# Performance work log

Measured on AMD Instinct MI355X. Metric: run time of the kernel, lower is better.

## Reference

```python
"""Two-layer bidirectional hybrid encoder trunk (Griffin-style parallel merge).

Each layer (macaron layout, pre-RMSNorm, adaLN conditioning from c):
  x += 1/2 * gate0 * SwiGLU(mod0(RMSNorm(x)))
  h  = mod1(RMSNorm(x)); one combined input projection -> [q | k | v | lru_x | lru_gate | merge gates]
       A: bidirectional RG-LRU (centred width-4 depthwise conv, forward + backward scans, GeLU gate)
       B: grouped-query attention, per-head RMS q/k norm, 2-D axial rotary over the token grid,
          bidirectional, swept in 128-query blocks
       y = W_out( sigmoid(g_A) * W_A(A) + sigmoid(g_B) * W_B(B) )
  x += gate1 * y
  x += 1/2 * gate2 * SwiGLU(mod2(RMSNorm(x)))
final RMSNorm.

Inputs: x (BATCH, SEQ, D_MODEL) f32, c (BATCH, D_MODEL) f32, per-layer weights stacked on a leading DEPTH axis.
Output: (BATCH, SEQ, D_MODEL).
"""
import jax, jax.numpy as jnp
from jax import lax

D_MODEL = 1024
BATCH = 8
SEQ = 4096
DEPTH = 2

HEAD_DIM = 128
N_Q_HEADS = 8
N_KV_HEADS = 2
GROUP = N_Q_HEADS // N_KV_HEADS
ATTN_WIDTH = N_Q_HEADS * HEAD_DIM
KV_WIDTH = N_KV_HEADS * HEAD_DIM
Q_BLOCK = 128
ROPE_THETA = 10000.0
ROPE_AXIS_DIM = HEAD_DIM // 2
GRID_W = 64
LRU_WIDTH = D_MODEL
LRU_BLOCKS = 8
LRU_BLOCK_W = LRU_WIDTH // LRU_BLOCKS
LRU_C = 8.0
CONV_WIDTH = 4
CONV_PAD_LEFT = 2
N_DIR = 2
D_FF = 2816
FFN_RES = 0.5
N_MOD = 9
EPS = 1e-6
SPLITS = [ATTN_WIDTH,
          ATTN_WIDTH + KV_WIDTH,
          ATTN_WIDTH + 2 * KV_WIDTH,
          ATTN_WIDTH + 2 * KV_WIDTH + LRU_WIDTH,
          ATTN_WIDTH + 2 * KV_WIDTH + 2 * LRU_WIDTH]
IN_COLS = ATTN_WIDTH + 2 * KV_WIDTH + 2 * LRU_WIDTH + 2 * D_MODEL


def _rmsnorm(x, g):
    xf = x.astype(jnp.float32)
    y = xf * lax.rsqrt(jnp.mean(xf * xf, axis=-1, keepdims=True) + EPS) * g.astype(jnp.float32)
    return y.astype(x.dtype)


def _modulate(h, shift, scale):
    return h * (1 + scale[:, None, :]) + shift[:, None, :]


def _swiglu(h, w_up, w_down):
    gate, up = jnp.split(h @ w_up, 2, axis=-1)
    return (jax.nn.silu(gate) * up) @ w_down


def _axial_rope_tables(S):
    rows = S // GRID_W
    row_ids = jnp.broadcast_to(jnp.arange(rows, dtype=jnp.float32)[:, None], (rows, GRID_W)).reshape(S)
    col_ids = jnp.broadcast_to(jnp.arange(GRID_W, dtype=jnp.float32)[None, :], (rows, GRID_W)).reshape(S)
    inv_freq = ROPE_THETA ** (-jnp.arange(0, ROPE_AXIS_DIM, 2, dtype=jnp.float32) / ROPE_AXIS_DIM)
    ang = jnp.concatenate([row_ids[:, None] * inv_freq, col_ids[:, None] * inv_freq], axis=-1)
    return jnp.cos(ang), jnp.sin(ang)


def _apply_rope(x, cos, sin):
    B, S, H, Dh = x.shape
    xp = x.astype(jnp.float32).reshape(B, S, H, Dh // 2, 2)
    x0, x1 = xp[..., 0], xp[..., 1]
    c = cos[None, :, None, :]
    s = sin[None, :, None, :]
    out = jnp.stack([x0 * c - x1 * s, x0 * s + x1 * c], axis=-1).reshape(B, S, H, Dh)
    return out.astype(x.dtype)


def _grid_attention(q, k, v, q_g, k_g):
    B, S = q.shape[0], q.shape[1]
    cos, sin = _axial_rope_tables(S)
    q = _apply_rope(_rmsnorm(q, q_g), cos, sin)
    k = _apply_rope(_rmsnorm(k, k_g), cos, sin)
    n_blk = S // Q_BLOCK
    qb = q.reshape(B, n_blk, Q_BLOCK, N_KV_HEADS, GROUP, HEAD_DIM).transpose(1, 0, 2, 3, 4, 5)
    scale = HEAD_DIM ** -0.5

    def one_block(qblk):
        s = jnp.einsum('bqkgd,bskd->bkgqs', qblk, k).astype(jnp.float32) * scale
        p = jax.nn.softmax(s, axis=-1).astype(v.dtype)
        return jnp.einsum('bkgqs,bskd->bqkgd', p, v)

    o = lax.map(one_block, qb)
    return o.transpose(1, 0, 2, 3, 4, 5).reshape(B, S, ATTN_WIDTH)


def _centred_dwconv(x, w, b):
    rhs = w[:, None, :].astype(x.dtype)
    y = lax.conv_general_dilated(x, rhs, window_strides=(1,),
                                 padding=[(CONV_PAD_LEFT, CONV_WIDTH - 1 - CONV_PAD_LEFT)],
                                 dimension_numbers=('NWC', 'WIO', 'NWC'),
                                 feature_group_count=LRU_WIDTH)
    return y + b


def _rg_lru(x, w_a, b_a, w_x, b_x, lam, reverse):
    B, S, W = x.shape
    xb = x.reshape(B, S, LRU_BLOCKS, LRU_BLOCK_W)
    r = jax.nn.sigmoid(jnp.einsum('bshi,hij->bshj', xb, w_a.astype(jnp.float32)) + b_a).reshape(B, S, W)
    i = jax.nn.sigmoid(jnp.einsum('bshi,hij->bshj', xb, w_x.astype(jnp.float32)) + b_x).reshape(B, S, W)
    log_a = -LRU_C * r * jax.nn.softplus(-lam.astype(jnp.float32))
    a = jnp.exp(log_a)
    u = jnp.sqrt(-jnp.expm1(2.0 * log_a)) * (i * x)

    def combine(e1, e2):
        a1, b1 = e1
        a2, b2 = e2
        return a1 * a2, a2 * b1 + b2

    _, h = lax.associative_scan(combine, (a, u), axis=1, reverse=reverse)
    return h


def _token_mixers(h, w_in, q_g, k_g, conv_w, conv_b, wa, ba, wx, bx, lam, w_attn_o, w_lru_o, w_out):
    B, S, _ = h.shape
    proj = h @ w_in
    q, k, v, lx, lg, gates = jnp.split(proj, SPLITS, axis=-1)
    attn = _grid_attention(q.reshape(B, S, N_Q_HEADS, HEAD_DIM),
                           k.reshape(B, S, N_KV_HEADS, HEAD_DIM),
                           v.reshape(B, S, N_KV_HEADS, HEAD_DIM), q_g, k_g)
    xc = _centred_dwconv(lx, conv_w, conv_b).astype(jnp.float32)
    h_lru = (_rg_lru(xc, wa[0], ba[0], wx[0], bx[0], lam[0], False)
             + _rg_lru(xc, wa[1], ba[1], wx[1], bx[1], lam[1], True))
    lru = h_lru.astype(h.dtype) * jax.nn.gelu(lg)
    g_attn, g_lru = jnp.split(jax.nn.sigmoid(gates), 2, axis=-1)
    merged = g_attn * (attn @ w_attn_o) + g_lru * (lru @ w_lru_o)
    return merged @ w_out


def setup_inputs(seed: int = 0) -> dict:
    key = jax.random.key(seed)
    ks = jax.random.split(key, 24)
    f32 = jnp.float32

    def nrm(k, shape, scale):
        return jax.random.normal(k, shape, f32) * scale

    a0 = jax.random.uniform(ks[17], (DEPTH, N_DIR, LRU_WIDTH), f32, 0.9, 0.999)
    return {
        "x": nrm(ks[0], (BATCH, SEQ, D_MODEL), 1.0),
        "c": nrm(ks[1], (BATCH, D_MODEL), 1.0),
        "ada_w": nrm(ks[2], (DEPTH, D_MODEL, N_MOD * D_MODEL), 0.5 * D_MODEL ** -0.5),
        "ada_b": nrm(ks[3], (DEPTH, N_MOD * D_MODEL), 0.02),
        "norm_g": 1.0 + nrm(ks[4], (DEPTH, 3, D_MODEL), 0.05),
        "ffn1_up": nrm(ks[5], (DEPTH, D_MODEL, 2 * D_FF), D_MODEL ** -0.5),
        "ffn1_down": nrm(ks[6], (DEPTH, D_FF, D_MODEL), D_FF ** -0.5),
        "w_in": nrm(ks[7], (DEPTH, D_MODEL, IN_COLS), D_MODEL ** -0.5),
        "q_norm_g": 1.0 + nrm(ks[8], (DEPTH, HEAD_DIM), 0.05),
        "k_norm_g": 1.0 + nrm(ks[9], (DEPTH, HEAD_DIM), 0.05),
        "conv_w": nrm(ks[10], (DEPTH, CONV_WIDTH, LRU_WIDTH), CONV_WIDTH ** -0.5),
        "conv_b": nrm(ks[11], (DEPTH, LRU_WIDTH), 0.02),
        "lru_wa": nrm(ks[12], (DEPTH, N_DIR, LRU_BLOCKS, LRU_BLOCK_W, LRU_BLOCK_W), LRU_BLOCK_W ** -0.5),
        "lru_ba": nrm(ks[13], (DEPTH, N_DIR, LRU_BLOCKS, LRU_BLOCK_W), 0.1),
        "lru_wx": nrm(ks[14], (DEPTH, N_DIR, LRU_BLOCKS, LRU_BLOCK_W, LRU_BLOCK_W), LRU_BLOCK_W ** -0.5),
        "lru_bx": nrm(ks[15], (DEPTH, N_DIR, LRU_BLOCKS, LRU_BLOCK_W), 0.1),
        "lru_lambda": jnp.log(a0) - jnp.log1p(-a0),
        "w_attn_o": nrm(ks[16], (DEPTH, ATTN_WIDTH, D_MODEL), ATTN_WIDTH ** -0.5),
        "w_lru_o": nrm(ks[18], (DEPTH, LRU_WIDTH, D_MODEL), LRU_WIDTH ** -0.5),
        "w_out": nrm(ks[19], (DEPTH, D_MODEL, D_MODEL), D_MODEL ** -0.5),
        "ffn2_up": nrm(ks[20], (DEPTH, D_MODEL, 2 * D_FF), D_MODEL ** -0.5),
        "ffn2_down": nrm(ks[21], (DEPTH, D_FF, D_MODEL), D_FF ** -0.5),
        "final_g": 1.0 + nrm(ks[22], (D_MODEL,), 0.05),
    }


def reference(x, c, ada_w, ada_b, norm_g, ffn1_up, ffn1_down, w_in, q_norm_g, k_norm_g,
              conv_w, conv_b, lru_wa, lru_ba, lru_wx, lru_bx, lru_lambda,
              w_attn_o, w_lru_o, w_out, ffn2_up, ffn2_down, final_g):
    B = x.shape[0]
    c_act = jax.nn.silu(c)
    for l in range(DEPTH):
        mod = (c_act @ ada_w[l] + ada_b[l]).reshape(B, N_MOD, D_MODEL)
        h = _modulate(_rmsnorm(x, norm_g[l, 0]), mod[:, 0], mod[:, 1])
        x = x + FFN_RES * mod[:, 2][:, None, :] * _swiglu(h, ffn1_up[l], ffn1_down[l])
        h = _modulate(_rmsnorm(x, norm_g[l, 1]), mod[:, 3], mod[:, 4])
        y = _token_mixers(h, w_in[l], q_norm_g[l], k_norm_g[l], conv_w[l], conv_b[l],
                          lru_wa[l], lru_ba[l], lru_wx[l], lru_bx[l], lru_lambda[l],
                          w_attn_o[l], w_lru_o[l], w_out[l])
        x = x + mod[:, 5][:, None, :] * y
        h = _modulate(_rmsnorm(x, norm_g[l, 2]), mod[:, 6], mod[:, 7])
        x = x + FFN_RES * mod[:, 8][:, None, :] * _swiglu(h, ffn2_up[l], ffn2_down[l])
    return _rmsnorm(x, final_g)
```

## Files before the change

### kernel.hip

```cpp
#include <hip/hip_runtime.h>
#include <hip/hip_bf16.h>
#include <hip/hip_cooperative_groups.h>
#include <cstdio>
#include <cstdint>
namespace cg = cooperative_groups;
#ifndef MK_ONE_LAUNCH
#define MK_ONE_LAUNCH 1
#endif
__device__ __forceinline__ int opaque_tid() { int t = threadIdx.x; asm volatile("" : "+v"(t)); return t; }
#define LAS __attribute__((address_space(3)))
#define PROBE 0
#define XB_TMO      128
#define XB_XCNT(j)  (256  + 64 * (j))
#define XB_XSUB(j)  (1280 + 64 * (j))
#define XB_XGEN(j)  (2304 + 64 * (j))
#define XB_TOP      3328
#define XB_TOPGEN   3392
#define XCD_BAR_WORDS 3456
#define XB_SPIN_CAP (1u << 18)

__device__ __forceinline__ unsigned xb_ld(unsigned* p)              { return __hip_atomic_load(p, __ATOMIC_RELAXED, __HIP_MEMORY_SCOPE_AGENT); }
__device__ __forceinline__ unsigned xb_add(unsigned* p, unsigned v) { return __hip_atomic_fetch_add(p, v, __ATOMIC_RELAXED, __HIP_MEMORY_SCOPE_AGENT); }
__device__ __forceinline__ unsigned xb_xcc_id() { return (unsigned)__builtin_amdgcn_s_getreg((3 << 11) | 20) & 0xFu; }
#define XB_SPIN(cond, bar) do { unsigned _sp = 0; while (cond) { __builtin_amdgcn_s_sleep(1); \
// ... 784 lines not shown
            const float* W = a.in[type ? I_WX : I_WA] + (size_t)(((l * 2 + d) * 8 + hb)) * 128 * 128;
            bf16_t* WT = (bf16_t*)(ws + W_LRU) + (size_t)((hb * 2 + d) * 2 + type) * 128 * 128;
            transpose_item(W, 128, 128, WT, kb, n0, n0, scr, lane, -1.4426950408889634f);
        }
    }
}


__device__ __forceinline__ void phase_sw(const Args& a, int l, LAS unsigned char* lds) {
    const int tid = opaque_tid(), lane = tid & 63, wave = tid >> 6, G = gridDim.x;
    LAS float* sh = (LAS float*)lds;
    LAS float* part = (LAS float*)(lds + 32768);
    const float* modl = (const float*)(a.ws + WS_MOD) + (size_t)l * 8 * NMODV;
    float* SW = (float*)(a.ws + WS_SW + (size_t)l * SW_LAYER);
    for (int item = blockIdx.x; item < 66; item += G) {
        const int mm = item / 22, col0 = (item % 22) * 256;
        for (int i = tid; i < NB * DM; i += NTHR) { const int b = i >> 10, k = i & 1023; sh[i] = modl[(size_t)(b * 9 + 3 * mm) * DM + k]; }
        __syncthreads();
        const f32x4 s = gemv8_block(a.in[mm == 0 ? I_UP1 : (mm == 1 ? I_WIN : I_UP2)] + (size_t)l * DM * INC, INC, col0, sh, part, tid);
        const int col = col0 + 4 * lane; int np = col;
        if (mm != 1) { const int half = col / DFF, j = col % DFF; np = 256 * (j / 128) + 128 * half + (j % 128); }
        *(f32x4*)(SW + (size_t)(mm * 8 + wave) * INC + np) = s;
    }
}

__device__ __forceinline__ void phase_norm(const float* xin, const float* g, const float* modl, int ishift, int iscale, bf16_t* H) {
    const int tid = opaque_tid(), lane = tid & 63, wave = tid >> 6;
    const int gw = blockIdx.x * NWAVES + wave, NGW = gridDim.x * NWAVES;
    f32x4 v[4], vn[4];
    if (gw < NT_TOK) {
#pragma unroll
        for (int j = 0; j < 4; ++j) v[j] = ((const f32x4*)(xin + (size_t)gw * DM) + lane)[64 * j];
    }
    for (int m = gw; m < NT_TOK; m += NGW) {
        const int b = m >> 12, mn = m + NGW;
        if (mn < NT_TOK) {
#pragma unroll
            for (int j = 0; j < 4; ++j) vn[j] = ((const f32x4*)(xin + (size_t)mn * DM) + lane)[64 * j];
        }
        const f32x4* gr = (const f32x4*)g + lane;
        const f32x4* shr = (const f32x4*)(modl + (size_t)(b * 9 + ishift) * DM) + lane;
        const f32x4* scr = (const f32x4*)(modl + (size_t)(b * 9 + iscale) * DM) + lane;
        float s = 0.f;
#pragma unroll
        for (int j = 0; j < 4; ++j) s += (v[j].x * v[j].x + v[j].y * v[j].y) + (v[j].z * v[j].z + v[j].w * v[j].w);
        const float rstd = rsqrtf(wave_sum(s) * (1.f / DM) + EPSN);
        u32x2* o8 = (u32x2*)(H + (size_t)m * DM) + lane;
#pragma unroll
        for (int j = 0; j < 4; ++j) { const f32x4 gg = gr[64 * j], sh = shr[64 * j], sl = scr[64 * j];
            const f32x4 y = v[j] * rstd * gg * (sl + 1.f) + sh;
            o8[64 * j] = (u32x2){pk2(y.x, y.y), pk2(y.z, y.w)}; }
#pragma unroll
        for (int j = 0; j < 4; ++j) v[j] = vn[j];
    }
}
__device__ __forceinline__ void phase_final_norm(float* x, const float* g) {
    const int tid = opaque_tid(), lane = tid & 63, wave = tid >> 6;
    const int gw = blockIdx.x * NWAVES + wave, NGW = gridDim.x * NWAVES;
    f32x4 v[4], vn[4];
    if (gw < NT_TOK) {
#pragma unroll
        for (int j = 0; j < 4; ++j) v[j] = ((const f32x4*)(x + (size_t)gw * DM) + lane)[64 * j];
    }
    for (int m = gw; m < NT_TOK; m += NGW) {
        const int mn = m + NGW;
        if (mn < NT_TOK) {
#pragma unroll
            for (int j = 0; j < 4; ++j) vn[j] = ((const f32x4*)(x + (size_t)mn * DM) + lane)[64 * j];
        }
        f32x4* xr = (f32x4*)(x + (size_t)m * DM) + lane; const f32x4* gr = (const f32x4*)g + lane;
        float s = 0.f;
#pragma unroll
        for (int j = 0; j < 4; ++j) s += (v[j].x * v[j].x + v[j].y * v[j].y) + (v[j].z * v[j].z + v[j].w * v[j].w);
        const float rstd = rsqrtf(wave_sum(s) * (1.f / DM) + EPSN);
#pragma unroll
        for (int j = 0; j < 4; ++j) xr[64 * j] = v[j] * rstd * gr[64 * j];
#pragma unroll
        for (int j = 0; j < 4; ++j) v[j] = vn[j];
    }
}
__device__ __forceinline__ void phase_qk(bf16_t* K, const float* kg, const f32x2* rope) {
    const int tid = opaque_tid(), lane = tid & 63, wave = tid >> 6;
    const int gw = blockIdx.x * NWAVES + wave, NGW = gridDim.x * NWAVES;
    const int d0 = (lane & 31) * 4;
    const f32x4 kgv = *(const f32x4*)(kg + d0);
    for (int m0 = gw; m0 < NT_TOK; m0 += 4 * NGW) {
        u32x2 r0[4]; f32x4 cs[4];
#pragma unroll
        for (int i = 0; i < 4; ++i) { const int m = m0 + i * NGW;
            if (m < NT_TOK) { r0[i] = *(const u32x2*)(K + (size_t)m * 256 + lane * 4); cs[i] = *(const f32x4*)((const float*)(rope + (size_t)(m & (SEQ - 1)) * 64 + (d0 >> 1))); } }
#pragma unroll
        for (int i = 0; i < 4; ++i) { const int m = m0 + i * NGW;
            if (m < NT_TOK) {
                const float x[4] = { bflo(r0[i].x), bfhi(r0[i].x), bflo(r0[i].y), bfhi(r0[i].y) };
                float ss = (x[0] * x[0] + x[1] * x[1]) + (x[2] * x[2] + x[3] * x[3]);
                ss += __shfl_xor(ss, 1); ss += __shfl_xor(ss, 2); ss += __shfl_xor(ss, 4); ss += __shfl_xor(ss, 8); ss += __shfl_xor(ss, 16);
                const float rstd = rsqrtf(ss * (1.f / 128.f) + EPSN);
                const float y0 = x[0] * rstd * kgv.x, y1 = x[1] * rstd * kgv.y, y2 = x[2] * rstd * kgv.z, y3 = x[3] * rstd * kgv.w;
                *(u32x2*)(K + (size_t)m * 256 + lane * 4) = (u32x2){pk2(y0 * cs[i].x - y1 * cs[i].y, y0 * cs[i].y + y1 * cs[i].x), pk2(y2 * cs[i].z - y3 * cs[i].w, y2 * cs[i].w + y3 * cs[i].z)};
            } }
    }
}


__device__ __forceinline__ float xlane16(float v, int d, int q) {
    const unsigned u = __float_as_uint(v);
    auto p = __builtin_amdgcn_permlane16_swap(u, u, false, false);
    if (d == 0) { auto t = __builtin_amdgcn_permlane32_swap(p[1], p[1], false, false);
                  return __uint_as_float((q & 1) ? p[0] : t[0]); }
    else        { auto t = __builtin_amdgcn_permlane32_swap(p[0], p[0], false, false);
                  return __uint_as_float((q & 1) ? t[1] : p[1]); }
}
__device__ __forceinline__ float xlane32(float v, int d) {
    const unsigned u = __float_as_uint(v);
    auto r = __builtin_amdgcn_permlane32_swap(u, u, false, false);
    return __uint_as_float(d == 0 ? r[0] : r[1]);
}
__device__ __forceinline__ float xlast(float v, int d) {
    const unsigned u = __float_as_uint(v);
    auto r = __builtin_amdgcn_permlane32_swap(u, u, false, false);
    const unsigned w = d == 0 ? r[1] : r[0];
    auto t = __builtin_amdgcn_permlane16_swap(w, w, false, false);
    return __uint_as_float(d == 0 ? t[1] : t[0]);
}
template <int MODE>
__device__ __forceinline__ void phase_lru(const Args& a, int l, LAS unsigned char* lds, bf16_t* LOUT) {
    const int tid = opaque_tid(), lane = tid & 63, wave = tid >> 6, cl = lane & 15, q = lane >> 4, G = gridDim.x;
    const bf16_t* LX = (const bf16_t*)(a.ws + WS_LX); const bf16_t* LG = (const bf16_t*)(a.ws + WS_LG);
    const bf16_t* WL = (const bf16_t*)(a.ws + W_LRU);
    f32x2* CAR = (f32x2*)(a.ws + WS_CAR);
    LAS float* hf = (LAS float*)(lds + LDS_HF);
    const int rt = tid >> 4, cgp = tid & 15;
    for (int it = blockIdx.x; it < NB * NCHK * 8; it += G) {
        const int hb = it & 7, bc = it >> 3, b = bc >> 5, c = bc & 31;
        const int chw = hb * 128 + wave * 16 + cl;
        {
            const int chb = hb * 128 + cgp * 8;
            float w[4][8], bias[8];
#pragma unroll
            for (int j = 0; j < 4; ++j) { const f32x4 w0 = *(const f32x4*)(a.in[I_CONVW] + (size_t)(l * 4 + j) * DM + chb), w1 = *(const f32x4*)(a.in[I_CONVW] + (size_t)(l * 4 + j) * DM + chb + 4);
                w[j][0] = w0.x; w[j][1] = w0.y; w[j][2] = w0.z; w[j][3] = w0.w; w[j][4] = w1.x; w[j][5] = w1.y; w[j][6] = w1.z; w[j][7] = w1.w; }
            { const f32x4 b0 = *(const f32x4*)(a.in[I_CONVB] + (size_t)l * DM + chb), b1 = *(const f32x4*)(a.in[I_CONVB] + (size_t)l * DM + chb + 4);
              bias[0] = b0.x; bias[1] = b0.y; bias[2] = b0.z; bias[3] = b0.w; bias[4] = b1.x; bias[5] = b1.y; bias[6] = b1.z; bias[7] = b1.w; }
            u32x4 raw[7];
#pragma unroll
            for (int i = 0; i < 7; ++i) { const int s = c * TC + 4 * rt - 2 + i;
                raw[i] = (s >= 0 && s < SEQ) ? *(const u32x4*)(LX + (size_t)(b * SEQ + s) * DM + chb) : (u32x4){0u, 0u, 0u, 0u}; }
#pragma unroll
            for (int o = 0; o < 4; ++o) {
                float y[8];
#pragma unroll
                for (int e = 0; e < 8; ++e) y[e] = bias[e];
#pragma unroll
                for (int j = 0; j < 4; ++j) { const u32x4 r = raw[o + j];
                    y[0] += bflo(r.x) * w[j][0]; y[1] += bfhi(r.x) * w[j][1]; y[2] += bflo(r.y) * w[j][2]; y[3] += bfhi(r.y) * w[j][3];
                    y[4] += bflo(r.z) * w[j][4]; y[5] += bfhi(r.z) * w[j][5]; y[6] += bflo(r.w) * w[j][6]; y[7] += bfhi(r.w) * w[j][7]; }
                *(LAS u32x4*)(lds + LDS_XC + (4 * rt + o) * XC_STRIDE + cgp * 16) = (u32x4){pk2(y[0], y[1]), pk2(y[2], y[3]), pk2(y[4], y[5]), pk2(y[6], y[7])};
            }
        }
        __syncthreads();
#pragma unroll 1
        for (int d = 0; d < 2; ++d) {
            bf16x8 wf[2][4];
#pragma unroll
            for (int ty = 0; ty < 2; ++ty)
#pragma unroll
                for (int ks = 0; ks < 4; ++ks)
                    wf[ty][ks] = *(const bf16x8*)(WL + (size_t)((hb * 2 + d) * 2 + ty) * 16384 + (wave * 16 + cl) * 128 + ks * 32 + q * 8);
            const float ba = a.in[I_BA][(l * 2 + d) * DM + chw], bx = a.in[I_BX][(l * 2 + d) * DM + chw];
            const float sp8 = -8.f * 1.4426950408889634f * log1pf(__expf(-a.in[I_LAM][(l * 2 + d) * DM + chw]));
            float hc = 0.f, lsum = 0.f;
            if (MODE == 1) {
                const f32x2* cp = CAR + (size_t)((b * 2 + d) * NCHK) * DM + chw;
#pragma unroll
                for (int g8 = 0; g8 < NCHK / 8; ++g8) {
                    f32x2 cv[8];
#pragma unroll
                    for (int e = 0; e < 8; ++e) { const int cc = d == 0 ? g8 * 8 + e : NCHK - 1 - (g8 * 8 + e); cv[e] = cp[(size_t)cc * DM]; }
#pragma unroll
                    for (int e = 0; e < 8; ++e) { const int cc = d == 0 ? g8 * 8 + e : NCHK - 1 - (g8 * 8 + e); const bool on = d == 0 ? cc < c : cc > c;
                        hc = (on ? cv[e].x : 1.f) * hc + (on ? cv[e].y : 0.f); }
                }
            }
            const int pos = d == 0 ? q : 3 - q;
#pragma unroll 1
            for (int hf4 = 0; hf4 < 2; ++hf4) {
                float av[4][4], uv[4][4], A4[4], H4[4];
#pragma unroll
                for (int mi = 0; mi < 4; ++mi) {
                    const int mt = d == 0 ? hf4 * 4 + mi : 7 - (hf4 * 4 + mi);
                    f32x4 accr = {0.f, 0.f, 0.f, 0.f}, acci = {0.f, 0.f, 0.f, 0.f};
#pragma unroll
                    for (int ks = 0; ks < 4; ++ks) {
                        const bf16x8 af = *(const LAS bf16x8*)(lds + LDS_XC + (mt * 16 + cl) * XC_STRIDE + ks * 64 + q * 16);
                        accr = __builtin_amdgcn_mfma_f32_16x16x32_bf16(af, wf[0][ks], accr, 0, 0, 0);
                        acci = __builtin_amdgcn_mfma_f32_16x16x32_bf16(af, wf[1][ks], acci, 0, 0, 0);
                    }
#pragma unroll
                    for (int j = 0; j < 4; ++j) {
                        const float xv = __uint_as_float((unsigned)(*(const LAS unsigned short*)(lds + LDS_XC + (mt * 16 + 4 * q + j) * XC_STRIDE + (wave * 16 + cl) * 2)) << 16);
                        const float rg = sigm(accr[j] + ba), ig = sigm(acci[j] + bx);
                        const float la = rg * sp8;
                        const float aa = __builtin_amdgcn_exp2f(la);
                        av[mi][j] = aa; uv[mi][j] = __builtin_amdgcn_sqrtf(fmaxf(1.f - aa * aa, 0.f)) * (ig * xv);
                        if (MODE == 0) lsum += la;
                    }
                    A4[mi] = (av[mi][0] * av[mi][1]) * (av[mi][2] * av[mi][3]);
                    if (d == 0) H4[mi] = ((uv[mi][0] * av[mi][1] + uv[mi][1]) * av[mi][2] + uv[mi][2]) * av[mi][3] + uv[mi][3];
                    else        H4[mi] = ((uv[mi][3] * av[mi][2] + uv[mi][2]) * av[mi][1] + uv[mi][1]) * av[mi][0] + uv[mi][0];
                }
                float Ae[4], He[4], At[4], Ht[4];
#pragma unroll
                for (int mi = 0; mi < 4; ++mi) {
                    { const float A1 = xlane16(A4[mi], d, q), H1 = xlane16(H4[mi], d, q); if (pos >= 1) { H4[mi] = A4[mi] * H1 + H4[mi]; A4[mi] = A4[mi] * A1; } }
                    { const float A2 = xlane32(A4[mi], d), H2 = xlane32(H4[mi], d); if (pos >= 2) { H4[mi] = A4[mi] * H2 + H4[mi]; A4[mi] = A4[mi] * A2; } }
                    Ae[mi] = xlane16(A4[mi], d, q); He[mi] = xlane16(H4[mi], d, q);
                    if (pos == 0) { Ae[mi] = 1.f; He[mi] = 0.f; }
                    At[mi] = xlast(A4[mi], d); Ht[mi] = xlast(H4[mi], d);
                }
#pragma unroll
                for (int mi = 0; mi < 4; ++mi) {
                    const int mt = d == 0 ? hf4 * 4 + mi : 7 - (hf4 * 4 + mi);
                    if (MODE == 1) {
                        float h = Ae[mi] * hc + He[mi];
                        if (d == 0) {
#pragma unroll
                            for (int j = 0; j < 4; ++j) { h = av[mi][j] * h + uv[mi][j]; hf[(mt * 16 + 4 * q + j) * HF_STRIDE + wave * 16 + cl] = h; }
                        } else {
#pragma unroll
                            for (int j = 3; j >= 0; --j) { h = av[mi][j] * h + uv[mi][j]; hf[(mt * 16 + 4 * q + j) * HF_STRIDE + wave * 16 + cl] += h; }
                        }
                    }
                    hc = At[mi] * hc + Ht[mi];
                }
            }
            if (MODE == 0) {
                lsum += __shfl_xor(lsum, 16); lsum += __shfl_xor(lsum, 32);
                if (q == 0) CAR[(size_t)((b * 2 + d) * NCHK + c) * DM + chw] = (f32x2){__builtin_amdgcn_exp2f(lsum), hc};
            }
        }
        __syncthreads();
        if (MODE == 1) {
#pragma unroll
            for (int o = 0; o < 4; ++o) {
                const int r = 4 * rt + o;
                const f32x4 h0 = *(const LAS f32x4*)(hf + r * HF_STRIDE + cgp * 8), h1 = *(const LAS f32x4*)(hf + r * HF_STRIDE + cgp * 8 + 4);
                const u32x4* gp = (const u32x4*)(LG + (size_t)(b * SEQ + c * TC + r) * DM + hb * 128 + cgp * 8);
                const u32x4 g = *gp;
                float x[8] = { bflo(g.x), bfhi(g.x), bflo(g.y), bfhi(g.y), bflo(g.z), bfhi(g.z), bflo(g.w), bfhi(g.w) };
                const float hh[8] = { h0.x, h0.y, h0.z, h0.w, h1.x, h1.y, h1.z, h1.w };
                float y[8];
#pragma unroll
                for (int e = 0; e < 8; ++e) { const float v = x[e]; const float t = 1.5957691216057308f * (v + 0.044715f * v * v * v); y[e] = hh[e] * (v * sigm(t)); }
                *(u32x4*)(LOUT + (size_t)(b * SEQ + c * TC + r) * DM + hb * 128 + cgp * 8) = (u32x4){pk2(y[0], y[1]), pk2(y[2], y[3]), pk2(y[4], y[5]), pk2(y[6], y[7])};
            }
            __syncthreads();
        }
    }
}


__device__ __forceinline__ float gran_wait(const unsigned long long* g, unsigned tag) {
    unsigned long long v; unsigned spins = 0;
    for (;;) { v = __hip_atomic_load(g, __ATOMIC_RELAXED, __HIP_MEMORY_SCOPE_AGENT); if ((unsigned)(v >> 32) == tag) break; __builtin_amdgcn_s_sleep(1); if (++spins > (1u << 22)) break; }
    return __uint_as_float((unsigned)v);
}
__device__ __forceinline__ void gran_put(unsigned long long* g, unsigned tag, float v) {
    __hip_atomic_store(g, ((unsigned long long)tag << 32) | (unsigned long long)__float_as_uint(v), __ATOMIC_RELAXED, __HIP_MEMORY_SCOPE_AGENT);
}
template <int D>
__device__ __forceinline__ void lru_chain_pass(const Args& a, int l, LAS unsigned char* lds, int chain, int j) {
    const int tid = opaque_tid(), lane = tid & 63, wave = tid >> 6, cl = lane & 15, q = lane >> 4;
    const int b = chain >> 3, hb = chain & 7, jj = D == 1 ? 3 - j : j;
    const bf16_t* LX = (const bf16_t*)(a.ws + WS_LX); bf16_t* LG = (bf16_t*)(a.ws + WS_LG); bf16_t* HB = (bf16_t*)(a.ws + WS_H);
    const bf16_t* WL = (const bf16_t*)(a.ws + W_LRU);
    LAS float* hf = (LAS float*)(lds + LDS_HF); LAS float* hin_s = (LAS float*)(lds + LDS_HIN); LAS float* cw = (LAS float*)(lds + LDS_CW);
    const int rt = tid >> 4, cgp = tid & 15;
    const int chl = wave * 16 + cl, chw = hb * 128 + chl, chb = hb * 128 + cgp * 8;
    for (int i = tid; i < 640; i += NTHR) { const int row = i >> 7, ch = i & 127; cw[i] = row < 4 ? a.in[I_CONVW][(size_t)(l * 4 + row) * DM + hb * 128 + ch] : a.in[I_CONVB][(size_t)l * DM + hb * 128 + ch]; }
    bf16x8 wf[2][4];
#pragma unroll
    for (int ty = 0; ty < 2; ++ty)
#pragma unroll
        for (int ks = 0; ks < 4; ++ks)
            wf[ty][ks] = *(const bf16x8*)(WL + (size_t)((hb * 2 + D) * 2 + ty) * 16384 + chl * 128 + ks * 32 + q * 8);
    const float ba = -1.4426950408889634f * a.in[I_BA][(l * 2 + D) * DM + chw], bx = -1.4426950408889634f * a.in[I_BX][(l * 2 + D) * DM + chw];
    const f32x4 ba4 = {ba, ba, ba, ba}, bx4 = {bx, bx, bx, bx};
    const float sp8 = -8.f * 1.4426950408889634f * log1pf(__expf(-a.in[I_LAM][(l * 2 + D) * DM + chw]));
    const int pos = D == 0 ? q : 3 - q;
    const int ak1 = (((D == 0 ? lane - 16 : lane + 16) & 63) << 2), ak2 = (((D == 0 ? lane - 32 : lane + 32) & 63) << 2), ak3 = (((D == 0 ? lane - 48 : lane + 48) & 63) << 2);
    const bool c1 = pos >= 1, c2 = pos >= 2, c3 = pos >= 3;
#define BPERM(ad, v) __int_as_float(__builtin_amdgcn_ds_bpermute((ad), __float_as_int(v)))
    const unsigned tag = (unsigned)l + 1u;
    unsigned long long* gb = (unsigned long long*)(a.ws + WS_GRAN) + (size_t)((chain * 2 + D) * 32) * 384 + (size_t)chl * 3;
#define LRU_CHUNK(r) (D == 1 ? 4 * (7 - (r)) + j : 4 * (r) + j)
#define LRU_LOAD_RAW(cc) do { _Pragma("unroll") for (int i = 0; i < 7; ++i) { const int s = (cc) * TC + 4 * rt - 2 + i; \
        raw[i] = (s >= 0 && s < SEQ) ? *(const u32x4*)(LX + (size_t)(b * SEQ + s) * DM + chb) : (u32x4){0u, 0u, 0u, 0u}; } } while (0)
    u32x4 raw[7];
    LRU_LOAD_RAW(LRU_CHUNK(0));
    __syncthreads();
#pragma unroll 1
    for (int r = 0; r < 8; ++r) {
        const int c = LRU_CHUNK(r);
        const int xco = (r & 1) ? LDS_APL : LDS_XC;
        {
            float y[4][8];
            { const f32x4 b0 = *(const LAS f32x4*)(cw + 512 + cgp * 8), b1 = *(const LAS f32x4*)(cw + 512 + cgp * 8 + 4);
#pragma unroll
              for (int o = 0; o < 4; ++o) { y[o][0] = b0.x; y[o][1] = b0.y; y[o][2] = b0.z; y[o][3] = b0.w; y[o][4] = b1.x; y[o][5] = b1.y; y[o][6] = b1.z; y[o][7] = b1.w; } }
#pragma unroll
            for (int jt = 0; jt < 4; ++jt) {
                const f32x4 w0 = *(const LAS f32x4*)(cw + jt * 128 + cgp * 8), w1 = *(const LAS f32x4*)(cw + jt * 128 + cgp * 8 + 4);
#pragma unroll
                for (int o = 0; o < 4; ++o) { const u32x4 rr = raw[o + jt];
                    y[o][0] += bflo(rr.x) * w0.x; y[o][1] += bfhi(rr.x) * w0.y; y[o][2] += bflo(rr.y) * w0.z; y[o][3] += bfhi(rr.y) * w0.w;
                    y[o][4] += bflo(rr.z) * w1.x; y[o][5] += bfhi(rr.z) * w1.y; y[o][6] += bflo(rr.w) * w1.z; y[o][7] += bfhi(rr.w) * w1.w; }
            }
#pragma unroll
            for (int o = 0; o < 4; ++o)
                *(LAS u32x4*)(lds + xco + (4 * rt + o) * XC_STRIDE + cgp * 16) = (u32x4){pk2(y[o][0], y[o][1]), pk2(y[o][2], y[o][3]), pk2(y[o][4], y[o][5]), pk2(y[o][6], y[o][7])};
        }
        __syncthreads();
        if (r + 1 < 8) LRU_LOAD_RAW(LRU_CHUNK(r + 1));
        u32x4 pg[4], ph[4];
        if (D == 0) {
#pragma unroll
            for (int o = 0; o < 4; ++o) { const size_t goff = (size_t)(b * SEQ + c * TC + o * 32 + (lane >> 1)) * DM + hb * 128 + wave * 16 + (lane & 1) * 8; pg[o] = *(const u32x4*)(LG + goff); ph[o] = *(const u32x4*)(HB + goff); }
        }
        float hc = 0.f, Ac = 1.f;
#pragma unroll 1
        for (int hf4 = 0; hf4 < 2; ++hf4) {
            float av[4][4], uv[4][4], A4[4], H4[4];
#pragma unroll
            for (int mi = 0; mi < 4; ++mi) {
                const int mt = D == 0 ? hf4 * 4 + mi : 7 - (hf4 * 4 + mi);
                f32x4 accr, acci;
#pragma unroll
                for (int ks = 0; ks < 4; ++ks) {
                    const bf16x8 af = *(const LAS bf16x8*)(lds + xco + (mt * 16 + cl) * XC_STRIDE + ks * 64 + q * 16);
                    accr = __builtin_amdgcn_mfma_f32_16x16x32_bf16(af, wf[0][ks], ks == 0 ? ba4 : accr, 0, 0, 0);
                    acci = __builtin_amdgcn_mfma_f32_16x16x32_bf16(af, wf[1][ks], ks == 0 ? bx4 : acci, 0, 0, 0);
                }
#pragma unroll
                for (int jx = 0; jx < 4; ++jx) {
                    const float xv = __uint_as_float((unsigned)(*(const LAS unsigned short*)(lds + xco + (mt * 16 + 4 * q + jx) * XC_STRIDE + chl * 2)) << 16);
                    const float rg = __builtin_amdgcn_rcpf(1.f + __builtin_amdgcn_exp2f(accr[jx])), ig = __builtin_amdgcn_rcpf(1.f + __builtin_amdgcn_exp2f(acci[jx]));
                    const float aa = __builtin_amdgcn_exp2f(rg * sp8);
                    av[mi][jx] = aa; uv[mi][jx] = __builtin_amdgcn_sqrtf(fmaf(-aa, aa, 1.f)) * (ig * xv);
                }
                A4[mi] = (av[mi][0] * av[mi][1]) * (av[mi][2] * av[mi][3]);
                if (D == 0) H4[mi] = ((uv[mi][0] * av[mi][1] + uv[mi][1]) * av[mi][2] + uv[mi][2]) * av[mi][3] + uv[mi][3];
                else        H4[mi] = ((uv[mi][3] * av[mi][2] + uv[mi][2]) * av[mi][1] + uv[mi][1]) * av[mi][0] + uv[mi][0];
            }
            float Ae[4], He[4], At[4], Ht[4];
#pragma unroll
            for (int mi = 0; mi < 4; ++mi) {
                const float A1 = BPERM(ak1, A4[mi]), H1 = BPERM(ak1, H4[mi]), A2 = BPERM(ak2, A4[mi]), H2 = BPERM(ak2, H4[mi]), A3 = BPERM(ak3, A4[mi]), H3 = BPERM(ak3, H4[mi]);
                float eA = c3 ? A3 : 1.f, eH = c3 ? H3 : 0.f;
                { const float a = c2 ? A2 : 1.f, h = c2 ? H2 : 0.f; eH = a * eH + h; eA = a * eA; }
                { const float a = c1 ? A1 : 1.f, h = c1 ? H1 : 0.f; eH = a * eH + h; eA = a * eA; }
                Ae[mi] = eA; He[mi] = eH;
                float tA = A4[mi] * eA, tH = A4[mi] * eH + H4[mi];
                { const float a = c3 ? 1.f : A3, h = c3 ? 0.f : H3; tH = a * tH + h; tA = a * tA; }
                { const float a = c2 ? 1.f : A2, h = c2 ? 0.f : H2; tH = a * tH + h; tA = a * tA; }
                { const float a = c1 ? 1.f : A1, h = c1 ? 0.f : H1; tH = a * tH + h; tA = a * tA; }
                At[mi] = tA; Ht[mi] = tH;
            }
#pragma unroll
            for (int mi = 0; mi < 4; ++mi) {
                const int mt = D == 0 ? hf4 * 4 + mi : 7 - (hf4 * 4 + mi);
                float h = Ae[mi] * hc + He[mi], ap = Ac * Ae[mi];
#pragma unroll
                for (int jx = 0; jx < 4; ++jx) { const int jt = D == 0 ? jx : 3 - jx; const int t = mt * 16 + 4 * q + jt;
                    h = av[mi][jt] * h + uv[mi][jt]; ap = ap * av[mi][jt];
                    ((LAS unsigned*)hf)[t * HF_STRIDE + chl] = pk2(h, ap); }
                hc = At[mi] * hc + Ht[mi]; Ac = Ac * At[mi];
            }
        }
        if (q == 0) {
            const int rho = 4 * r + jj;
            if (jj < 3) { gran_put(gb + (size_t)rho * 384 + 1, tag, Ac); gran_put(gb + (size_t)rho * 384 + 2, tag, hc); }
            float hin = 0.f;
            if (r > 0) hin = gran_wait(gb + (size_t)(4 * r - 1) * 384, tag);
            for (int k = 0; k < jj; ++k) { const float A = gran_wait(gb + (size_t)(4 * r + k) * 384 + 1, tag), H = gran_wait(gb + (size_t)(4 * r + k) * 384 + 2, tag); hin = A * hin + H; }
            if (jj == 3) gran_put(gb + (size_t)rho * 384, tag, Ac * hin + hc);
            hin_s[chl] = hin;
        }
        asm volatile("s_waitcnt lgkmcnt(0)" ::: "memory");
#pragma unroll
        for (int o = 0; o < 4; ++o) {
            const int rr = o * 32 + (lane >> 1), cb8 = wave * 16 + (lane & 1) * 8;
            const u32x4 w0 = *(const LAS u32x4*)((const LAS unsigned*)hf + rr * HF_STRIDE + cb8), w1 = *(const LAS u32x4*)((const LAS unsigned*)hf + rr * HF_STRIDE + cb8 + 4);
            const f32x4 i0 = *(const LAS f32x4*)(hin_s + cb8), i1 = *(const LAS f32x4*)(hin_s + cb8 + 4);
            float hh[8] = { bflo(w0.x) + bfhi(w0.x) * i0.x, bflo(w0.y) + bfhi(w0.y) * i0.y, bflo(w0.z) + bfhi(w0.z) * i0.z, bflo(w0.w) + bfhi(w0.w) * i0.w,
                            bflo(w1.x) + bfhi(w1.x) * i1.x, bflo(w1.y) + bfhi(w1.y) * i1.y, bflo(w1.z) + bfhi(w1.z) * i1.z, bflo(w1.w) + bfhi(w1.w) * i1.w };
            const size_t goff = (size_t)(b * SEQ + c * TC + rr) * DM + hb * 128 + cb8;
            if (D == 1) {
                *(u32x4*)(HB + goff) = (u32x4){pk2(hh[0], hh[1]), pk2(hh[2], hh[3]), pk2(hh[4], hh[5]), pk2(hh[6], hh[7])};
            } else {
                const u32x4 g = pg[o], hbv = ph[o];
                const float x[8] = { bflo(g.x), bfhi(g.x), bflo(g.y), bfhi(g.y), bflo(g.z), bfhi(g.z), bflo(g.w), bfhi(g.w) };
                const float hb8[8] = { bflo(hbv.x), bfhi(hbv.x), bflo(hbv.y), bfhi(hbv.y), bflo(hbv.z), bfhi(hbv.z), bflo(hbv.w), bfhi(hbv.w) };
                float yy[8];
#pragma unroll
                for (int e = 0; e < 8; ++e) { const float v = x[e]; const float t = 1.5957691216057308f * (v + 0.044715f * v * v * v); yy[e] = (hh[e] + hb8[e]) * (v * sigm(t)); }
                *(u32x4*)(LG + goff) = (u32x4){pk2(yy[0], yy[1]), pk2(yy[2], yy[3]), pk2(yy[4], yy[5]), pk2(yy[6], yy[7])};
            }
        }
    }
    __syncthreads();
#undef LRU_CHUNK
#undef LRU_LOAD_RAW
#undef BPERM
}
__device__ __forceinline__ void phase_lru_chain(const Args& a, int l, LAS unsigned char* lds) {
    if (gridDim.x != 256) return;
    const int bx = blockIdx.x, chain = bx & 63, j = bx >> 6;
    lru_chain_pass<1>(a, l, lds, chain, j);
    lru_chain_pass<0>(a, l, lds, chain, j);
}

#ifndef PROBE
#define PROBE 0
#endif
__host__ __device__ constexpr int probe_dup(int s) {
    return (((PROBE & 1) && (s == 1 || s == 2 || s == 4 || s == 7 || s == 8 || s == 10 || s == 11)) || ((PROBE & 2) && s == 6) || ((PROBE & 4) && (s == 5 || s == 6)) || ((PROBE & 8) && (s == 0 || s == 3 || s == 9))) ? 1 : 0;
}
constexpr int probe_player() { int n = 0; for (int s = 0; s < 12; ++s) n += 1 + probe_dup(s); return n; }
constexpr int PLAYER = probe_player();
constexpr int N_PHASES = 2 + 2 * PLAYER;
__global__ void __launch_bounds__(NTHR, 2) mega_fwd(Args a0) {
    extern __shared__ __attribute__((aligned(16))) unsigned char lds_raw[];
    LAS unsigned char* lds = (LAS unsigned char*)lds_raw;
    cg::grid_group grid = cg::this_grid();
    volatile LAS unsigned* bst = (volatile LAS unsigned*)(lds + LDS_MISC + 64);
    if (threadIdx.x < 2) bst[threadIdx.x] = 0u;
    __syncthreads();
    XcdBarrier xbar = xcd_barrier_post((unsigned*)(a0.ws + WS_BAR), bst);
    const int G = gridDim.x, bx = blockIdx.x;
    const int ph_lo = a0.ph_lo, ph_hi = a0.ph_hi;
    for (int p = ph_lo; p < ph_hi; ++p) {
        ArgsP ap = (ArgsP)__builtin_amdgcn_kernarg_segment_ptr(); asm volatile("" : "+s"(ap));
        const Args& a = *(const Args*)ap;
        unsigned char* ws = a.ws;
        bf16_t* H = (bf16_t*)(ws + WS_H); bf16_t* ACT = (bf16_t*)(ws + WS_ACT);
        bf16_t* Qb = (bf16_t*)(ws + WS_Q); bf16_t* Kb = (bf16_t*)(ws + WS_K); bf16_t* Vb = (bf16_t*)(ws + WS_V);
        bf16_t* LXb = (bf16_t*)(ws + WS_LX); bf16_t* LGb = (bf16_t*)(ws + WS_LG); bf16_t* GTb = (bf16_t*)(ws + WS_GT);
        const float* mod = (const float*)(ws + WS_MOD);
        float* X = a.out;
        if (p == 0) { phase_mod_rope(a, lds); }
        else if (p == N_PHASES - 1) { phase_final_norm(X, a.in[I_FING]); }
        else {
#if PROBE
            int l, s; bool dry = false;
            { int r = p - 1; l = r / PLAYER; r -= l * PLAYER;
              for (s = 0; s < 12; ++s) { const int n = 1 + probe_dup(s); if (r < n) { dry = (r + 1 < n); break; } r -= n; } }
#else
            const int l = (p - 1) / 12, s = (p - 1) % 12; constexpr bool dry = false;
#endif
            if (s == 3 || s == 9 || s == 5) continue;
            const float* modl = mod + (size_t)l * 8 * NMODV;
            const float* xin0 = (l == 0) ? a.in[I_X] : (const float*)X;
            switch (s) {
            case 0: {
                phase_convert_weights(a, l, lds);
                if (l == 0) phase_norm(xin0, a.in[I_NORMG], modl, 0, 1, H);
            } break;
#ifndef NO_G1
            case 1: case 10: {
                pg8::Gemm g{s == 1 ? H : (const bf16_t*)(ws + WS_XB2), (const bf16_t*)(ws + (s == 1 ? W_UP1 : W_UP2)), NT_TOK, NUP, DM}; pg8::StaticOrder S; S.init(NT_TOK, NUP, G, bx);
                EpiSwiglu E{ap, l, s};
                pg8::gemm_phase<EpiSwiglu, pg8::StaticOrder, true, true>(lds, g, S, E);
            } break;
#endif
#ifndef NO_G2
            case 2: case 8: case 11: {
                const bf16_t* A = s == 8 ? H : ACT; const bf16_t* Bt = (const bf16_t*)(ws + (s == 2 ? W_DN1 : (s == 8 ? W_OUT : W_DN2)));
                pg8::Gemm g{A, Bt, NT_TOK, DM, s == 8 ? DM : DFF}; pg8::StaticOrder S; S.init(NT_TOK, DM, G, bx);
                EpiResid E{ap, l, s, dry ? 1 : 0};
                pg8::gemm_phase<EpiResid, pg8::StaticOrder, true, true>(lds, g, S, E);
            } break;
#endif
#ifndef NO_G3
            case 4: {
                pg8::Gemm g{H, (const bf16_t*)(ws + W_IN), NT_TOK, INC, DM}; pg8::StaticOrder S; S.init(NT_TOK, INC, G, bx);
                EpiInproj E{ap, l, lds};
                pg8::gemm_phase<EpiInproj, pg8::StaticOrder, true, true>(lds, g, S, E);
            } break;
#endif
#ifndef NO_P5
            case 5: {
                if (!dry) phase_qk(Kb, a.in[I_KG] + l * 128, (const f32x2*)(ws + WS_ROPE));
            } break;
#endif
#ifndef NO_P6
            case 6: {
#ifndef NO_ATT
                if (!PROBE || (PROBE & 2) || !dry) for (int it = bx; it < NB * 8 * 16; it += G) {
                    const int b = it & 7, u = it >> 3, h = u >> 4, qb = u & 15;
                    const size_t qoff = ((size_t)(b * SEQ + qb * 256)) * DM + h * 128, koff = (size_t)b * SEQ * 256 + (h >> 2) * 128;
                    att::attn_dense_body(Qb + qoff, Kb + koff, Vb + koff, (dry ? H : Qb) + qoff, SEQ, (char*)lds_raw, a.in[I_QG] + l * 128, (const float*)(ws + WS_ROPE), qb * 256);
                    __syncthreads();
                }
#endif
#ifndef NO_LRU1
                if (!dry) phase_lru_chain(a, l, lds);
#endif
            } break;
#endif
#ifndef NO_G4
            case 7: {
                for (int h2 = 0; h2 < 2; ++h2) {
                    pg8::Gemm g{h2 ? LGb : Qb, (const bf16_t*)(ws + (h2 ? W_LO : W_AO)), NT_TOK, DM, DM}; pg8::StaticOrder S; S.init(NT_TOK, DM, G, bx);
                    EpiGate E{ap, h2};
                    pg8::gemm_phase<EpiGate, pg8::StaticOrder, true, true>(lds, g, S, E);
                    __syncthreads();
                }
            } break;
#endif
            default: break;
            }
        }
        if (p + 1 < ph_hi) { if (p == 0) grid.sync(); else xcd_barrier(xbar); if (PROBE & 16) xcd_barrier(xbar); }
    }
}

extern "C" void kernel_launch(void* const* d_in, const int* in_sizes, int n_in, void* d_out, int out_size, void* d_ws, size_t ws_size, hipStream_t stream) {
    static int grid = 0;
    if (grid == 0) {
        if (n_in != 23 || ws_size < WS_END) { fprintf(stderr, "kernel_launch: unexpected n_in %d or ws_size %zu (< %zu)\n", n_in, ws_size, (size_t)WS_END); grid = -1; return; }
        int dev = 0, cus = 0, per_cu = 0;
        hipGetDevice(&dev); hipDeviceGetAttribute(&cus, hipDeviceAttributeMultiprocessorCount, dev);
        if (hipFuncSetAttribute((const void*)mega_fwd, hipFuncAttributeMaxDynamicSharedMemorySize, LDS_BYTES) != hipSuccess) { fprintf(stderr, "kernel_launch: hipFuncSetAttribute failed\n"); grid = -1; return; }
        if (hipOccupancyMaxActiveBlocksPerMultiprocessor(&per_cu, (const void*)mega_fwd, NTHR, LDS_BYTES) != hipSuccess || per_cu < 1) { fprintf(stderr, "kernel_launch: occupancy query says %d\n", per_cu); per_cu = 1; }
        (void)hipGetLastError();
        grid = cus >= 256 ? 256 : cus;
    }
    if (grid < 0) return;
    if (hipMemsetAsync((char*)d_ws + WS_BAR, 0, BAR_BYTES, stream) != hipSuccess) { fprintf(stderr, "kernel_launch: memset failed\n"); return; }
    Args a{};
    for (int i = 0; i < 23; ++i) a.in[i] = (const float*)d_in[i];
    a.out = (float*)d_out; a.ws = (unsigned char*)d_ws;
#if MK_ONE_LAUNCH
    a.ph_lo = 0; a.ph_hi = N_PHASES;
    void* args[] = {&a};
    hipError_t e = hipLaunchCooperativeKernel((const void*)mega_fwd, dim3(grid), dim3(NTHR), args, LDS_BYTES, stream);
    if (e != hipSuccess) fprintf(stderr, "cooperative launch failed: %s (grid %d)\n", hipGetErrorString(e), grid);
#else
    for (int p = 0; p < N_PHASES; ++p) {
        a.ph_lo = p; a.ph_hi = p + 1;
        hipLaunchKernelGGL(mega_fwd, dim3(grid), dim3(NTHR), LDS_BYTES, stream, a);
    }
#endif
}
```

Before: 5.490 ms.

## Batch LRU carry-chain polls into one spin loop and single-buffer conv LDS

The cross-block carry handoff in the bidirectional LRU scan now issues all needed atomic loads (previous chunk total plus up to three sibling A/H partials) together and spins until every tag matches, replacing the sequential per-value waits. This is meant to shorten the serialized latency of the carry chain. The conv output buffer in LDS is no longer double-buffered, and the epilogue remaps threads to the conv layout (rows 4*rt+o, columns chb). A full __syncthreads replaces the lgkmcnt wait. The risk is an extra block-wide barrier per chunk and a possible LDS write-after-read hazard on the single conv buffer.

```diff
diff --git a/kernel.hip b/kernel.hip
--- a/kernel.hip
+++ b/kernel.hip
@@ -1110,7 +1110,6 @@
 #pragma unroll 1
     for (int r = 0; r < 8; ++r) {
         const int c = LRU_CHUNK(r);
-        const int xco = (r & 1) ? LDS_APL : LDS_XC;
         {
             float y[4][8];
             { const f32x4 b0 = *(const LAS f32x4*)(cw + 512 + cgp * 8), b1 = *(const LAS f32x4*)(cw + 512 + cgp * 8 + 4);
@@ -1126,14 +1125,14 @@
             }
 #pragma unroll
             for (int o = 0; o < 4; ++o)
-                *(LAS u32x4*)(lds + xco + (4 * rt + o) * XC_STRIDE + cgp * 16) = (u32x4){pk2(y[o][0], y[o][1]), pk2(y[o][2], y[o][3]), pk2(y[o][4], y[o][5]), pk2(y[o][6], y[o][7])};
+                *(LAS u32x4*)(lds + LDS_XC + (4 * rt + o) * XC_STRIDE + cgp * 16) = (u32x4){pk2(y[o][0], y[o][1]), pk2(y[o][2], y[o][3]), pk2(y[o][4], y[o][5]), pk2(y[o][6], y[o][7])};
         }
         __syncthreads();
         if (r + 1 < 8) LRU_LOAD_RAW(LRU_CHUNK(r + 1));
         u32x4 pg[4], ph[4];
         if (D == 0) {
 #pragma unroll
-            for (int o = 0; o < 4; ++o) { const size_t goff = (size_t)(b * SEQ + c * TC + o * 32 + (lane >> 1)) * DM + hb * 128 + wave * 16 + (lane & 1) * 8; pg[o] = *(const u32x4*)(LG + goff); ph[o] = *(const u32x4*)(HB + goff); }
+            for (int o = 0; o < 4; ++o) { const size_t goff = (size_t)(b * SEQ + c * TC + 4 * rt + o) * DM + chb; pg[o] = *(const u32x4*)(LG + goff); ph[o] = *(const u32x4*)(HB + goff); }
         }
         float hc = 0.f, Ac = 1.f;
 #pragma unroll 1
@@ -1145,13 +1144,13 @@
                 f32x4 accr, acci;
 #pragma unroll
                 for (int ks = 0; ks < 4; ++ks) {
-                    const bf16x8 af = *(const LAS bf16x8*)(lds + xco + (mt * 16 + cl) * XC_STRIDE + ks * 64 + q * 16);
+                    const bf16x8 af = *(const LAS bf16x8*)(lds + LDS_XC + (mt * 16 + cl) * XC_STRIDE + ks * 64 + q * 16);
                     accr = __builtin_amdgcn_mfma_f32_16x16x32_bf16(af, wf[0][ks], ks == 0 ? ba4 : accr, 0, 0, 0);
                     acci = __builtin_amdgcn_mfma_f32_16x16x32_bf16(af, wf[1][ks], ks == 0 ? bx4 : acci, 0, 0, 0);
                 }
 #pragma unroll
                 for (int jx = 0; jx < 4; ++jx) {
-                    const float xv = __uint_as_float((unsigned)(*(const LAS unsigned short*)(lds + xco + (mt * 16 + 4 * q + jx) * XC_STRIDE + chl * 2)) << 16);
+                    const float xv = __uint_as_float((unsigned)(*(const LAS unsigned short*)(lds + LDS_XC + (mt * 16 + 4 * q + jx) * XC_STRIDE + chl * 2)) << 16);
                     const float rg = __builtin_amdgcn_rcpf(1.f + __builtin_amdgcn_exp2f(accr[jx])), ig = __builtin_amdgcn_rcpf(1.f + __builtin_amdgcn_exp2f(acci[jx]));
                     const float aa = __builtin_amdgcn_exp2f(rg * sp8);
                     av[mi][jx] = aa; uv[mi][jx] = __builtin_amdgcn_sqrtf(fmaf(-aa, aa, 1.f)) * (ig * xv);
@@ -1188,21 +1187,37 @@
         if (q == 0) {
             const int rho = 4 * r + jj;
             if (jj < 3) { gran_put(gb + (size_t)rho * 384 + 1, tag, Ac); gran_put(gb + (size_t)rho * 384 + 2, tag, hc); }
-            float hin = 0.f;
-            if (r > 0) hin = gran_wait(gb + (size_t)(4 * r - 1) * 384, tag);
-            for (int k = 0; k < jj; ++k) { const float A = gran_wait(gb + (size_t)(4 * r + k) * 384 + 1, tag), H = gran_wait(gb + (size_t)(4 * r + k) * 384 + 2, tag); hin = A * hin + H; }
+            const unsigned long long* gq = gb + (size_t)(4 * r) * 384;
+            const unsigned long long ready = (unsigned long long)tag << 32;
+            unsigned long long gv[7];
+            for (unsigned spins = 0;;) {
+                gv[0] = r > 0 ? __hip_atomic_load(gq - 384, __ATOMIC_RELAXED, __HIP_MEMORY_SCOPE_AGENT) : ready;
+#pragma unroll
+                for (int k = 0; k < 3; ++k) {
+                    gv[1 + 2 * k] = k < jj ? __hip_atomic_load(gq + k * 384 + 1, __ATOMIC_RELAXED, __HIP_MEMORY_SCOPE_AGENT) : ready;
+                    gv[2 + 2 * k] = k < jj ? __hip_atomic_load(gq + k * 384 + 2, __ATOMIC_RELAXED, __HIP_MEMORY_SCOPE_AGENT) : ready;
+                }
+                bool ok = true;
+#pragma unroll
+                for (int i = 0; i < 7; ++i) ok = ok && ((unsigned)(gv[i] >> 32) == tag);
+                if (ok) break;
+                __builtin_amdgcn_s_sleep(1); if (++spins > (1u << 22)) break;
+            }
+            float hin = __uint_as_float((unsigned)gv[0]);
+#pragma unroll
+            for (int k = 0; k < 3; ++k) if (k < jj) hin = __uint_as_float((unsigned)gv[1 + 2 * k]) * hin + __uint_as_float((unsigned)gv[2 + 2 * k]);
             if (jj == 3) gran_put(gb + (size_t)rho * 384, tag, Ac * hin + hc);
             hin_s[chl] = hin;
         }
-        asm volatile("s_waitcnt lgkmcnt(0)" ::: "memory");
+        __syncthreads();
 #pragma unroll
         for (int o = 0; o < 4; ++o) {
-            const int rr = o * 32 + (lane >> 1), cb8 = wave * 16 + (lane & 1) * 8;
-            const u32x4 w0 = *(const LAS u32x4*)((const LAS unsigned*)hf + rr * HF_STRIDE + cb8), w1 = *(const LAS u32x4*)((const LAS unsigned*)hf + rr * HF_STRIDE + cb8 + 4);
-            const f32x4 i0 = *(const LAS f32x4*)(hin_s + cb8), i1 = *(const LAS f32x4*)(hin_s + cb8 + 4);
+            const int rr = 4 * rt + o;
+            const u32x4 w0 = *(const LAS u32x4*)((const LAS unsigned*)hf + rr * HF_STRIDE + cgp * 8), w1 = *(const LAS u32x4*)((const LAS unsigned*)hf + rr * HF_STRIDE + cgp * 8 + 4);
+            const f32x4 i0 = *(const LAS f32x4*)(hin_s + cgp * 8), i1 = *(const LAS f32x4*)(hin_s + cgp * 8 + 4);
             float hh[8] = { bflo(w0.x) + bfhi(w0.x) * i0.x, bflo(w0.y) + bfhi(w0.y) * i0.y, bflo(w0.z) + bfhi(w0.z) * i0.z, bflo(w0.w) + bfhi(w0.w) * i0.w,
                             bflo(w1.x) + bfhi(w1.x) * i1.x, bflo(w1.y) + bfhi(w1.y) * i1.y, bflo(w1.z) + bfhi(w1.z) * i1.z, bflo(w1.w) + bfhi(w1.w) * i1.w };
-            const size_t goff = (size_t)(b * SEQ + c * TC + rr) * DM + hb * 128 + cb8;
+            const size_t goff = (size_t)(b * SEQ + c * TC + rr) * DM + chb;
             if (D == 1) {
                 *(u32x4*)(HB + goff) = (u32x4){pk2(hh[0], hh[1]), pk2(hh[2], hh[3]), pk2(hh[4], hh[5]), pk2(hh[6], hh[7])};
             } else {
```

New measurement: 5.442 ms, median of 3. No clear change (-0.9%).
